# Performance work log

Measured on AMD Instinct MI355X. Metric: run time of the kernel, lower is better.

Reference implementation:

```python
"""Two-layer interleaved hybrid backbone block for a diffusion / flow-matching generator over latent tokens.

Inputs:
  x      (BATCH, SEQ, D_MODEL)      noisy latent tokens (flattened grid, row = t // GRID_W, col = t % GRID_W)
  c      (BATCH, D_MODEL)           per-sample conditioning vector (timestep + pooled condition)
  ctx    (BATCH, CTX_LEN, D_MODEL)  context tokens (un-noised prefix of the same trunk)
  c_ctx  (D_MODEL,)                 learned constant modulation vector for context tokens
  plus all learned parameters (stacked per layer / per mixer type).
Output:
  (BATCH, SEQ, D_MODEL) latent stream after DEPTH layers.

Layer i uses token mixer (i mod 2): 0 = windowed GQA with per-head sink logit (banded 128-blocks),
1 = differential attention (swept over 128-query blocks). Every layer is followed by a squared-ReLU MLP.
Post-normalisation with DeepNorm: x <- LayerNorm(alpha * x + gate * sublayer(modulate(x))).
"""
import math
import jax, jax.numpy as jnp
from jax import lax

D_MODEL = 1024
BATCH = 16
SEQ = 2048
DEPTH = 2

GRID_W = 64
CTX_LEN = 256
N_MIXERS = 2
BLOCK = 128
WINDOW = 128
HEAD_DIM = 64
A_HEADS = D_MODEL // HEAD_DIM
A_KV_HEADS = max(1, A_HEADS // 8)
B_HEADS = D_MODEL // (2 * HEAD_DIM)
D_FF = 4 * D_MODEL
N_MOD = 6
ROPE_BASE = 10000.0
LN_EPS = 1e-5
SUBLN_EPS = 1e-5
NEG_INF = -1e30
DEEPNORM_ALPHA = (2 * DEPTH) ** 0.25
DEEPNORM_BETA = (8 * DEPTH) ** -0.25
N_A_LAYERS = (DEPTH + 1) // 2
N_B_LAYERS = DEPTH // 2


def layer_norm(x, g, b):
    x32 = x.astype(jnp.float32)
    mu = jnp.mean(x32, axis=-1, keepdims=True)
    var = jnp.mean(jnp.square(x32 - mu), axis=-1, keepdims=True)
    return ((x32 - mu) * lax.rsqrt(var + LN_EPS) * g + b).astype(x.dtype)


def axial_rope_tables(L):
    rows = L // GRID_W
    row = jnp.repeat(jnp.arange(rows, dtype=jnp.float32), GRID_W)
    col = jnp.tile(jnp.arange(GRID_W, dtype=jnp.float32), rows)
    n_freq = HEAD_DIM // 4
    inv = ROPE_BASE ** (-jnp.arange(n_freq, dtype=jnp.float32) / n_freq)
    ang = jnp.concatenate([row[:, None] * inv, col[:, None] * inv], axis=-1)
    return jnp.cos(ang), jnp.sin(ang)


def apply_rope(x, cos, sin):
    L = x.shape[1]
    shp = (1, L) + (1,) * (x.ndim - 3) + (HEAD_DIM // 2,)
    cs = cos.reshape(shp).astype(x.dtype)
    sn = sin.reshape(shp).astype(x.dtype)
    x1, x2 = jnp.split(x, 2, axis=-1)
    return jnp.concatenate([x1 * cs - x2 * sn, x1 * sn + x2 * cs], axis=-1)


def softmax_with_sink(s, sink):
    m = jnp.maximum(jnp.max(s, axis=-1, keepdims=True), sink)
    p = jnp.exp(s - m)
    return p / (jnp.sum(p, axis=-1, keepdims=True) + jnp.exp(sink - m))


def window_gqa(hx, hc, wq, wk, wv, wo, sink, cos, sin, need_ctx):
    B, L, _ = hx.shape
    C = hc.shape[1]
    G = A_HEADS // A_KV_HEADS
    nb = L // BLOCK
    scale = HEAD_DIM ** -0.5
    q = apply_rope((hx @ wq).reshape(B, L, A_KV_HEADS, G, HEAD_DIM), cos, sin)
    k = apply_rope((hx @ wk).reshape(B, L, A_KV_HEADS, HEAD_DIM), cos, sin)
    v = (hx @ wv).reshape(B, L, A_KV_HEADS, HEAD_DIM)
    kc = (hc @ wk).reshape(B, C, A_KV_HEADS, HEAD_DIM)
    vc = (hc @ wv).reshape(B, C, A_KV_HEADS, HEAD_DIM)
    sink_f = sink.astype(jnp.float32).reshape(A_KV_HEADS, G, 1, 1)
    pad = ((0, 0), (BLOCK, BLOCK), (0, 0), (0, 0))
    kp = jnp.pad(k, pad)
    vp = jnp.pad(v, pad)
    qb = jnp.moveaxis(q.reshape(B, nb, BLOCK, A_KV_HEADS, G, HEAD_DIM), 1, 0)
    qi = jnp.arange(BLOCK)[:, None]
    kj = jnp.arange(3 * BLOCK)[None, :]
    rel = qi + BLOCK - kj

    def block_fn(args):
        n, qblk = args
        kblk = lax.dynamic_slice_in_dim(kp, n * BLOCK, 3 * BLOCK, axis=1)
        vblk = lax.dynamic_slice_in_dim(vp, n * BLOCK, 3 * BLOCK, axis=1)
        kpos = n * BLOCK - BLOCK + kj
        valid = (jnp.abs(rel) <= WINDOW) & (kpos >= 0) & (kpos < L)
        s_lat = jnp.einsum('bqhgd,bkhd->bhgqk', qblk, kblk).astype(jnp.float32) * scale
        s_lat = jnp.where(valid, s_lat, NEG_INF)
        s_ctx = jnp.einsum('bqhgd,bchd->bhgqc', qblk, kc).astype(jnp.float32) * scale
        p = softmax_with_sink(jnp.concatenate([s_lat, s_ctx], axis=-1), sink_f).astype(v.dtype)
        o = jnp.einsum('bhgqk,bkhd->bqhgd', p[..., :3 * BLOCK], vblk)
        return o + jnp.einsum('bhgqc,bchd->bqhgd', p[..., 3 * BLOCK:], vc)

    ob = lax.map(block_fn, (jnp.arange(nb), qb))
    out_x = jnp.moveaxis(ob, 0, 1).reshape(B, L, A_HEADS * HEAD_DIM) @ wo
    out_c = None
    if need_ctx:
        qc = (hc @ wq).reshape(B, C, A_KV_HEADS, G, HEAD_DIM)
        s = jnp.einsum('bqhgd,bkhd->bhgqk', qc, kc).astype(jnp.float32) * scale
        p = softmax_with_sink(s, sink_f).astype(vc.dtype)
        out_c = jnp.einsum('bhgqk,bkhd->bqhgd', p, vc).reshape(B, C, A_HEADS * HEAD_DIM) @ wo
    return out_x, out_c


def diff_attention(hx, hc, wq, wk, wv, wo, lq1, lk1, lq2, lk2, subln_g, lam_init, cos, sin, need_ctx):
    B, L, _ = hx.shape
    C = hc.shape[1]
    H, d = B_HEADS, HEAD_DIM
    nb = L // BLOCK
    scale = d ** -0.5
    q = apply_rope((hx @ wq).reshape(B, L, H, 2, d), cos, sin)
    k = apply_rope((hx @ wk).reshape(B, L, H, 2, d), cos, sin)
    v = (hx @ wv).reshape(B, L, H, 2 * d)
    kc = (hc @ wk).reshape(B, C, H, 2, d)
    vc = (hc @ wv).reshape(B, C, H, 2 * d)
    lam = (jnp.exp(jnp.sum((lq1 * lk1).astype(jnp.float32)))
           - jnp.exp(jnp.sum((lq2 * lk2).astype(jnp.float32))) + lam_init)
    k_all = jnp.concatenate([k, kc], axis=1)
    v_all = jnp.concatenate([v, vc], axis=1)

    def diff_weights(qblk, keys):
        s = jnp.einsum('bqhtd,bkhtd->bhtqk', qblk, keys).astype(jnp.float32) * scale
        p = jax.nn.softmax(s, axis=-1)
        return p[:, :, 0] - lam * p[:, :, 1]

    def block_fn(qblk):
        a = diff_weights(qblk, k_all).astype(v.dtype)
        return jnp.einsum('bhqk,bkhe->bqhe', a, v_all)

    qb = jnp.moveaxis(q.reshape(B, nb, BLOCK, H, 2, d), 1, 0)
    ob = lax.map(block_fn, qb)
    ox = jnp.moveaxis(ob, 0, 1).reshape(B, L, H, 2 * d)

    def head_out(o):
        n = o.shape[1]
        o32 = o.astype(jnp.float32)
        o32 = o32 * lax.rsqrt(jnp.mean(jnp.square(o32), axis=-1, keepdims=True) + SUBLN_EPS)
        o32 = o32 * subln_g * (1.0 - lam_init)
        return o32.astype(o.dtype).reshape(B, n, H * 2 * d) @ wo

    out_x = head_out(ox)
    out_c = None
    if need_ctx:
        qc = (hc @ wq).reshape(B, C, H, 2, d)
        a = diff_weights(qc, kc).astype(vc.dtype)
        out_c = head_out(jnp.einsum('bhqk,bkhe->bqhe', a, vc))
    return out_x, out_c


def sqrelu_mlp(h, w1, w2):
    return jnp.square(jax.nn.relu(h @ w1)) @ w2


def setup_inputs(seed: int = 0) -> dict:
    key = jax.random.key(seed)
    ks = jax.random.split(key, 32)
    D = D_MODEL
    f32 = jnp.float32

    def nrm(k, shape, fan_in, gain=1.0):
        return jax.random.normal(k, shape, f32) * (gain * fan_in ** -0.5)

    def small(k, shape, s):
        return jax.random.normal(k, shape, f32) * s

    return {
        'x': jax.random.normal(ks[0], (BATCH, SEQ, D), f32),
        'c': jax.random.normal(ks[1], (BATCH, D), f32),
        'ctx': jax.random.normal(ks[2], (BATCH, CTX_LEN, D), f32),
        'c_ctx': jax.random.normal(ks[3], (D,), f32),
        'w_ada': nrm(ks[4], (DEPTH, D, N_MOD * D), D, 0.5),
        'b_ada': small(ks[5], (DEPTH, N_MOD * D), 0.02),
        'ln1_g': 1.0 + small(ks[6], (DEPTH, D), 0.05),
        'ln1_b': small(ks[7], (DEPTH, D), 0.02),
        'ln2_g': 1.0 + small(ks[8], (DEPTH, D), 0.05),
        'ln2_b': small(ks[9], (DEPTH, D), 0.02),
        'a_wq': nrm(ks[10], (N_A_LAYERS, D, A_HEADS * HEAD_DIM), D),
        'a_wk': nrm(ks[11], (N_A_LAYERS, D, A_KV_HEADS * HEAD_DIM), D),
        'a_wv': nrm(ks[12], (N_A_LAYERS, D, A_KV_HEADS * HEAD_DIM), D),
        'a_wo': nrm(ks[13], (N_A_LAYERS, A_HEADS * HEAD_DIM, D), A_HEADS * HEAD_DIM, DEEPNORM_BETA),
        'a_sink': small(ks[14], (N_A_LAYERS, A_HEADS), 1.0),
        'b_wq': nrm(ks[15], (N_B_LAYERS, D, B_HEADS * 2 * HEAD_DIM), D),
        'b_wk': nrm(ks[16], (N_B_LAYERS, D, B_HEADS * 2 * HEAD_DIM), D),
        'b_wv': nrm(ks[17], (N_B_LAYERS, D, B_HEADS * 2 * HEAD_DIM), D),
        'b_wo': nrm(ks[18], (N_B_LAYERS, B_HEADS * 2 * HEAD_DIM, D), B_HEADS * 2 * HEAD_DIM, DEEPNORM_BETA),
        'b_lq1': small(ks[19], (N_B_LAYERS, HEAD_DIM), 0.1),
        'b_lk1': small(ks[20], (N_B_LAYERS, HEAD_DIM), 0.1),
        'b_lq2': small(ks[21], (N_B_LAYERS, HEAD_DIM), 0.1),
        'b_lk2': small(ks[22], (N_B_LAYERS, HEAD_DIM), 0.1),
        'b_subln_g': 1.0 + small(ks[23], (N_B_LAYERS, 2 * HEAD_DIM), 0.05),
        'mlp_w1': nrm(ks[24], (DEPTH, D, D_FF), D),
        'mlp_w2': nrm(ks[25], (DEPTH, D_FF, D), D_FF, DEEPNORM_BETA),
    }


def reference(x, c, ctx, c_ctx, w_ada, b_ada, ln1_g, ln1_b, ln2_g, ln2_b,
              a_wq, a_wk, a_wv, a_wo, a_sink,
              b_wq, b_wk, b_wv, b_wo, b_lq1, b_lk1, b_lq2, b_lk2, b_subln_g,
              mlp_w1, mlp_w2):
    L = x.shape[1]
    cos, sin = axial_rope_tables(L)
    alpha = DEEPNORM_ALPHA
    for i in range(DEPTH):
        need_ctx = i < DEPTH - 1
        mod_x = jax.nn.silu(c) @ w_ada[i] + b_ada[i]
        mod_c = jax.nn.silu(c_ctx) @ w_ada[i] + b_ada[i]
        sh1, sc1, g1, sh2, sc2, g2 = jnp.split(mod_x[:, None, :], N_MOD, axis=-1)
        csh1, csc1, cg1, csh2, csc2, cg2 = jnp.split(mod_c, N_MOD, axis=-1)
        hx = x * (1.0 + sc1) + sh1
        hc = ctx * (1.0 + csc1) + csh1
        j = i // N_MIXERS
        if i % N_MIXERS == 0:
            ax, ac = window_gqa(hx, hc, a_wq[j], a_wk[j], a_wv[j], a_wo[j], a_sink[j], cos, sin, need_ctx)
        else:
            lam_init = 0.8 - 0.6 * math.exp(-0.3 * i)
            ax, ac = diff_attention(hx, hc, b_wq[j], b_wk[j], b_wv[j], b_wo[j],
                                    b_lq1[j], b_lk1[j], b_lq2[j], b_lk2[j], b_subln_g[j],
                                    lam_init, cos, sin, need_ctx)
        x = layer_norm(alpha * x + g1 * ax, ln1_g[i], ln1_b[i])
        fx = sqrelu_mlp(x * (1.0 + sc2) + sh2, mlp_w1[i], mlp_w2[i])
        x = layer_norm(alpha * x + g2 * fx, ln2_g[i], ln2_b[i])
        if need_ctx:
            ctx = layer_norm(alpha * ctx + cg1 * ac, ln1_g[i], ln1_b[i])
            fc = sqrelu_mlp(ctx * (1.0 + csc2) + csh2, mlp_w1[i], mlp_w2[i])
            ctx = layer_norm(alpha * ctx + cg2 * fc, ln2_g[i], ln2_b[i])
    return x
```

## Files before the change

kernel.hip:

```cpp
#include <hip/hip_runtime.h>
#include <hip/hip_cooperative_groups.h>
#include <cstdio>
#include <cstdint>
namespace cg = cooperative_groups;

constexpr int NB = 16, SEQ = 2048, CTXL = 256, DM = 1024, FF = 4096;
constexpr int ML = NB * SEQ, MC = NB * CTXL, MT = ML + MC;
constexpr int NMODC = 6 * DM;
constexpr float LOG2E = 1.4426950408889634f;
constexpr float DN_ALPHA = 1.4142135623730951f;
constexpr float LAM_INIT = 0.35550906759096926f;

namespace pg8 {
#define PG8_LAS __attribute__((address_space(3)))
typedef unsigned short bf16_t;
typedef short bf16x8 __attribute__((ext_vector_type(8)));
typedef float f32x4 __attribute__((ext_vector_type(4)));
typedef unsigned u32x4 __attribute__((ext_vector_type(4)));
constexpr int BM = 256, BK = 64, HALF = 128, HTB = HALF * BK * 2  , STAGE_BYTES = 8 * HTB, NXCD = 8, WGM = 8;

__host__ __device__ __forceinline__ int lds_byte(int r, int c) { const int st = (r >> 4) * 2 + (c >> 5), rr = r & 15, cc = c & 31, ob = rr * 64 + cc * 2; return st * 1024 + (ob ^ (((ob >> 9) & 1) << 5)); }
__host__ __device__ __forceinline__ void stage_rc(int b, int& R, int& C) { const int st = b / 1024, sb = b % 1024, swz = sb ^ (((sb >> 9) & 1) << 5); R = (st >> 1) * 16 + swz / 64; C = (st & 1) * 32 + (swz % 64) / 2; }
__host__ __device__ __forceinline__ int perm32(int rho) { const int n = rho >> 4, i = rho & 15; return 8 * (i >> 2) + 4 * n + (i & 3); }

// ... 289 lines not shown
    asm volatile("s_waitcnt vmcnt(0)" ::: "memory");
    __syncthreads();
    if (threadIdx.x == 0) {
        unsigned* bar = b.bar;
        __builtin_amdgcn_s_waitcnt(0);
        unsigned nloc = b.st[0], nx = b.st[1];
        if (nloc == 0u) { xcd_barrier_complete(bar, b.x, nloc, nx); b.st[0] = nloc; b.st[1] = nx; }
        const unsigned old = xb_add(&bar[XB_XSUB(b.x)], 1u);
        const unsigned gen = old / nloc;
        if (old + 1u == (gen + 1u) * nloc) {
            __builtin_amdgcn_fence(__ATOMIC_RELEASE, "agent");
            asm volatile("s_waitcnt vmcnt(0)" ::: "memory");
            const unsigned og = xb_add(&bar[XB_TOP], 1u);
            const unsigned tg = og / nx;
            if (og + 1u == (tg + 1u) * nx) xb_add(&bar[XB_TOPGEN], 1u);
            else XB_SPIN(xb_ld(&bar[XB_TOPGEN]) == tg, bar);
            __builtin_amdgcn_fence(__ATOMIC_ACQUIRE, "agent");
            xb_add(&bar[XB_XGEN(b.x)], 1u);
            asm volatile("s_waitcnt vmcnt(0)" ::: "memory");
        } else {
            XB_SPIN(xb_ld(&bar[XB_XGEN(b.x)]) == gen, bar);
            __builtin_amdgcn_fence(__ATOMIC_ACQUIRE, "agent");
            asm volatile("s_waitcnt vmcnt(0)" ::: "memory");
        }
    }
    __syncthreads();
}


__device__ __forceinline__ unsigned pk2(float lo, float hi) { f32x2_t v = {lo, hi}; bf16x2_t b = __builtin_convertvector(v, bf16x2_t); return __builtin_bit_cast(unsigned, b); }
__device__ __forceinline__ float wave_sum(float v) {
#pragma unroll
    for (int o = 1; o < 64; o <<= 1) v += __shfl_xor(v, o);
    return v;
}
__device__ __forceinline__ float half_max(float m) { auto rr = __builtin_amdgcn_permlane32_swap(__float_as_uint(m), __float_as_uint(m), false, false); return fmaxf(__uint_as_float(rr[0]), __uint_as_float(rr[1])); }
__device__ __forceinline__ float half_sum(float m) { auto rr = __builtin_amdgcn_permlane32_swap(__float_as_uint(m), __float_as_uint(m), false, false); return __uint_as_float(rr[0]) + __uint_as_float(rr[1]); }
__device__ __forceinline__ s16x4 vtr(LAS const unsigned char* p) { typedef short v4i16_t __attribute__((ext_vector_type(4))); return __builtin_bit_cast(s16x4, __builtin_amdgcn_ds_read_tr16_b64_v4i16((LAS v4i16_t*)p)); }

__device__ __forceinline__ void phase_mods(const Params& P, LAS unsigned char* lds) {
    int tid_ = threadIdx.x; asm volatile("" : "+v"(tid_));
    const int tid = tid_, lane = tid & 63, wave = __builtin_amdgcn_readfirstlane(tid >> 6);
    float* mod = (float*)(P.ws + WS_MOD);
    if (blockIdx.x == gridDim.x - 1 && tid == 0) {
        float s1 = 0.f, s2 = 0.f;
        for (int i = 0; i < 64; ++i) { s1 += P.in[19][i] * P.in[20][i]; s2 += P.in[21][i] * P.in[22][i]; }
        ((float*)(P.ws + WS_MISC))[0] = __expf(s1) - __expf(s2) + LAM_INIT;
    }
    if (blockIdx.x >= 192) return;
    LAS float* S = (LAS float*)lds;
    LAS float* red = (LAS float*)(lds + 17 * 1024 * 4);
    for (int i = tid; i < 17 * 1024; i += 512) { const int r = i >> 10, k = i & 1023; const float v = r < 16 ? P.in[1][r * 1024 + k] : P.in[3][k]; S[i] = v / (1.f + __expf(-v)); }
    __syncthreads();
    for (int u = blockIdx.x; u < 192; u += gridDim.x) {
        const int l = u / 96, g = u % 96, n = g * 64 + lane;
        const float* W = P.in[4] + (size_t)l * DM * NMODC + n;
        float acc[17];
#pragma unroll
        for (int r = 0; r < 17; ++r) acc[r] = 0.f;
        const int k0 = wave * 128;
#pragma unroll 2
        for (int k = k0; k < k0 + 128; k += 4) {
            const float w0 = W[(size_t)k * NMODC], w1 = W[(size_t)(k + 1) * NMODC], w2 = W[(size_t)(k + 2) * NMODC], w3 = W[(size_t)(k + 3) * NMODC];
#pragma unroll
            for (int r = 0; r < 17; ++r) { const f32x4 s = *(const LAS f32x4*)(S + r * 1024 + k); acc[r] += (w0 * s.x + w1 * s.y) + (w2 * s.z + w3 * s.w); }
        }
#pragma unroll
        for (int r = 0; r < 17; ++r) red[(wave * 17 + r) * 64 + lane] = acc[r];
        __syncthreads();
        for (int idx = tid; idx < 17 * 64; idx += 512) { const int r = idx >> 6, ln = idx & 63; float s = 0.f;
#pragma unroll
            for (int w = 0; w < 8; ++w) s += red[(w * 17 + r) * 64 + ln];
            const int nn = g * 64 + ln; mod[(size_t)(l * 17 + r) * NMODC + nn] = s + P.in[5][l * NMODC + nn]; }
        __syncthreads();
    }
}
__device__ __forceinline__ unsigned f2bf(float f) { unsigned u = __builtin_bit_cast(unsigned, f); return (u + 0x7fffu + ((u >> 16) & 1u)) >> 16; }
__device__ __forceinline__ unsigned pk2i(float lo, float hi) { return f2bf(lo) | (f2bf(hi) << 16); }
__device__ __forceinline__ void transpose_item(const float* W, int K, int N, bf16_t* WT, int row_off, bool perm, LAS float* scr, int item, int lane) {
    const int nblk = N / 32, kb = item / nblk, nb = item % nblk, k0 = 64 * kb, n0 = 32 * nb;
    int sp = n0 + (lane & 31);
    if (perm) { const int p = sp & 63; sp = (sp & ~63) + 16 * (p >> 5) + 4 * ((p >> 3) & 3) + (p & 3) + 32 * ((p >> 2) & 1); }
#pragma unroll 8
    for (int i = 0; i < 32; ++i) { const int kk = 2 * i + (lane >> 5); scr[kk * 33 + (lane & 31)] = W[(size_t)(k0 + kk) * N + sp]; }
    asm volatile("s_waitcnt lgkmcnt(0)" ::: "memory");
    const int c = lane & 7;
#pragma unroll
    for (int j = 0; j < 4; ++j) { const int n = (lane >> 3) + 8 * j; const LAS float* s = scr + (8 * c) * 33 + n;
        u32x4 o; o.x = pk2i(s[0 * 33], s[1 * 33]); o.y = pk2i(s[2 * 33], s[3 * 33]); o.z = pk2i(s[4 * 33], s[5 * 33]); o.w = pk2i(s[6 * 33], s[7 * 33]);
        *(u32x4*)(WT + (size_t)(row_off + n0 + n) * K + k0 + 8 * c) = o; }
    asm volatile("s_waitcnt lgkmcnt(0)" ::: "memory");
}
__device__ __forceinline__ void phase_weights(const Params& P, LAS unsigned char* lds) {
    int tid_ = threadIdx.x; asm volatile("" : "+v"(tid_));
    const int lane = tid_ & 63, wave = __builtin_amdgcn_readfirstlane(tid_ >> 6);
    LAS float* scr = (LAS float*)(lds + wave * 16384);
    const int gw = blockIdx.x * 8 + wave, NGW = gridDim.x * 8;
    unsigned char* ws = P.ws;
    constexpr int I_DD = 16 * 32, I_DK0 = 16 * 4, I_1 = 16 * 128, I_2 = 64 * 32;
    constexpr int NITEMS = (I_DD + 2 * I_DK0 + I_DD + I_1 + I_2) + (4 * I_DD + I_1 + I_2);
    for (int it = gw; it < NITEMS; it += NGW) {
        int r = it;
#define TR_ITEM(cnt, W, K, N, WT, roff, perm) if (r < (cnt)) { transpose_item((W), (K), (N), (bf16_t*)(ws + (WT)), (roff), (perm), scr, r, lane); continue; } r -= (cnt);
        TR_ITEM(I_DD,  P.in[10], DM, DM,  WS_WQKV0, 0, true)
        TR_ITEM(I_DK0, P.in[11], DM, 128, WS_WQKV0, DM, true)
        TR_ITEM(I_DK0, P.in[12], DM, 128, WS_WQKV0, DM + 128, false)
        TR_ITEM(I_DD,  P.in[13], DM, DM,  WS_WO0, 0, false)
        TR_ITEM(I_1,   P.in[24], DM, FF,  WS_W10, 0, false)
        TR_ITEM(I_2,   P.in[25], FF, DM,  WS_W20, 0, false)
        TR_ITEM(I_DD,  P.in[15], DM, DM,  WS_WQKV1, 0, true)
        TR_ITEM(I_DD,  P.in[16], DM, DM,  WS_WQKV1, DM, true)
        TR_ITEM(I_DD,  P.in[17], DM, DM,  WS_WQKV1, 2 * DM, false)
        TR_ITEM(I_DD,  P.in[18], DM, DM,  WS_WO1, 0, false)
        TR_ITEM(I_1,   P.in[24] + (size_t)DM * FF, DM, FF, WS_W11, 0, false)
        TR_ITEM(I_2,   P.in[25] + (size_t)FF * DM, FF, DM, WS_W21, 0, false)
#undef TR_ITEM
    }
}
template <bool DO_LN>
__device__ __forceinline__ void row_phase(int nrows, const float* srcL, const float* srcC, float* dstL, float* dstC, const float* lng, const float* lnb,
                                          const float* modl  , int sh_chunk, int sc_chunk, bf16_t* HB) {
    int tid_ = threadIdx.x; asm volatile("" : "+v"(tid_));
    const int lane = tid_ & 63, wave = __builtin_amdgcn_readfirstlane(tid_ >> 6);
    const int gw = blockIdx.x * 8 + wave, NGW = gridDim.x * 8;
    for (int row = gw; row < nrows; row += NGW) {
        const bool latent = row < ML;
        const size_t roff = latent ? (size_t)row * DM : (size_t)(row - ML) * DM;
        const f32x4* xr = (const f32x4*)((latent ? srcL : srcC) + roff) + lane;
        f32x4 v[4];
#pragma unroll
        for (int j = 0; j < 4; ++j) v[j] = xr[64 * j];
        if (DO_LN) {
            float s = 0.f;
#pragma unroll
            for (int j = 0; j < 4; ++j) s += (v[j].x + v[j].y) + (v[j].z + v[j].w);
            const float mean = wave_sum(s) * (1.f / DM); float s2 = 0.f;
#pragma unroll
            for (int j = 0; j < 4; ++j) { v[j] = v[j] - mean; s2 += (v[j].x * v[j].x + v[j].y * v[j].y) + (v[j].z * v[j].z + v[j].w * v[j].w); }
            const float rstd = 1.f / sqrtf(wave_sum(s2) * (1.f / DM) + 1e-5f);
            f32x4* yr = (f32x4*)((latent ? dstL : dstC) + roff) + lane;
#pragma unroll
            for (int j = 0; j < 4; ++j) { const f32x4 g = ((const f32x4*)lng)[lane + 64 * j], b = ((const f32x4*)lnb)[lane + 64 * j]; v[j] = v[j] * rstd * g + b; yr[64 * j] = v[j]; }
        }
        if (HB) {
            const float* mrow = modl + (size_t)(latent ? (row >> 11) : 16) * NMODC;
            u32x2* hr = (u32x2*)(HB + (size_t)row * DM) + lane;
#pragma unroll
            for (int j = 0; j < 4; ++j) { const f32x4 sh = ((const f32x4*)(mrow + sh_chunk * DM))[lane + 64 * j], sc = ((const f32x4*)(mrow + sc_chunk * DM))[lane + 64 * j];
                const f32x4 h = v[j] * (sc + 1.0f) + sh; u32x2 w; w.x = pk2(h.x, h.y); w.y = pk2(h.z, h.w); hr[64 * j] = w; }
        }
    }
}
#define MFMA32(a, b, c) __builtin_amdgcn_mfma_f32_32x32x16_bf16((a), (b), (c), 0, 0, 0)
template <int ND>
__device__ __forceinline__ void softmax_tile(f32x16& p0, f32x16& p1, float& m, float& l, f32x16 (&o)[ND], bf16x8 (&pb)[2][2]) {
    float mx = fmaxf(p0[0], p1[0]);
#pragma unroll
    for (int i = 1; i < 16; ++i) mx = fmaxf(mx, fmaxf(p0[i], p1[i]));
    mx = half_max(mx);
    const float mnew = fmaxf(m, mx);
    const float alpha = __builtin_amdgcn_exp2f(m - mnew);
    m = mnew;
    float rs = 0.f;
#pragma unroll
    for (int i = 0; i < 16; ++i) { p0[i] = __builtin_amdgcn_exp2f(p0[i] - mnew); p1[i] = __builtin_amdgcn_exp2f(p1[i] - mnew); rs += p0[i] + p1[i]; }
    l = l * alpha + rs;
#pragma unroll
    for (int d = 0; d < ND; ++d) o[d] = o[d] * alpha;
#pragma unroll
    for (int s = 0; s < 2; ++s) {
        u32x4 w0, w1;
        w0.x = pk2(p0[8 * s + 0], p0[8 * s + 1]); w0.y = pk2(p0[8 * s + 2], p0[8 * s + 3]); w0.z = pk2(p0[8 * s + 4], p0[8 * s + 5]); w0.w = pk2(p0[8 * s + 6], p0[8 * s + 7]);
        w1.x = pk2(p1[8 * s + 0], p1[8 * s + 1]); w1.y = pk2(p1[8 * s + 2], p1[8 * s + 3]); w1.z = pk2(p1[8 * s + 4], p1[8 * s + 5]); w1.w = pk2(p1[8 * s + 6], p1[8 * s + 7]);
        pb[0][s] = __builtin_bit_cast(bf16x8, w0); pb[1][s] = __builtin_bit_cast(bf16x8, w1);
    }
}
template <int ND, int VS>
__device__ __forceinline__ void pv_tile(f32x16 (&o)[ND], const bf16x8 (&pb)[2][2], LAS const unsigned char* vb, int voff) {
#pragma unroll
    for (int kt = 0; kt < 2; ++kt)
#pragma unroll
        for (int s = 0; s < 2; ++s)
#pragma unroll
            for (int d0 = 0; d0 < ND; ++d0) {
                LAS const unsigned char* a = vb + voff + (kt * 32 + s * 16) * VS + d0 * 64;
                const s16x4 lo = vtr(a), hi4 = vtr(a + 8 * VS);
                const bf16x8 vf = {lo[0], lo[1], lo[2], lo[3], hi4[0], hi4[1], hi4[2], hi4[3]};
                o[d0] = MFMA32(vf, pb[kt][s], o[d0]);
            }
}

__device__ __forceinline__ void attn_window_phase(const Params& P, LAS unsigned char* lds) {
    constexpr int KS = 144, VS = 192, STAGE = 64 * KS + 64 * VS;
    int tid_ = threadIdx.x; asm volatile("" : "+v"(tid_));
    const int tid = tid_, lane = tid & 63, wave = __builtin_amdgcn_readfirstlane(tid >> 6), r = lane & 31, hi = lane >> 5;
    const bf16_t* Q = (const bf16_t*)(P.ws + WS_Q); const bf16_t* Kg = (const bf16_t*)(P.ws + WS_K); const bf16_t* Vg = (const bf16_t*)(P.ws + WS_V);
    bf16_t* AO = (bf16_t*)(P.ws + WS_AO);
    const int voff = (4 * hi + ((lane & 15) >> 2)) * VS + (16 * ((lane >> 4) & 1) + 4 * (lane & 3)) * 2;
    const int lkey = tid >> 3, lch = tid & 7;
    for (int u = blockIdx.x; u < 2304; u += gridDim.x) {
        int b, hk, sb; bool isctx;
        if (u < 2048) { const int c = u & 255, i = u >> 8; b = i * 2 + (c & 1); hk = (c >> 1) & 1; sb = c >> 2; isctx = false; }
        else { const int c = u - 2048; b = c & 15; hk = (c >> 4) & 1; sb = c >> 5; isctx = true; }
        const int q0 = sb * 32;
        const int qrow0 = isctx ? ML + b * CTXL + q0 : b * SEQ + q0;
        int klo = 0, nlat = 0;
        if (!isctx) { klo = (q0 - 128 > 0 ? q0 - 128 : 0) & ~63; int khi = (q0 + 160 + 63) & ~63; if (khi > SEQ) khi = SEQ; nlat = (khi - klo) >> 6; }
        const int nt = nlat + 4;
        const int h = hk * 8 + wave;
        bf16x8 qf[4];
        { const bf16_t* qp = Q + (size_t)(qrow0 + r) * DM + h * 64 + 8 * hi;
#pragma unroll
          for (int d0 = 0; d0 < 4; ++d0) qf[d0] = *(const bf16x8*)(qp + d0 * 16); }
        float m = P.in[14][h] * LOG2E, l = hi ? 0.f : 1.f;
        f32x16 o[2];
#pragma unroll
        for (int d = 0; d < 2; ++d)
#pragma unroll
            for (int i = 0; i < 16; ++i) o[d][i] = 0.f;
        u32x4 kreg, vreg;
#define TILE_ROW0(t) ((t) < nlat ? b * SEQ + klo + (t) * 64 : ML + b * CTXL + ((t) - nlat) * 64)
#define LOAD_TILE0(t) do { const size_t go = (size_t)(TILE_ROW0(t) + lkey) * 128 + hk * 64 + lch * 8; kreg = *(const u32x4*)(Kg + go); vreg = *(const u32x4*)(Vg + go); } while (0)
#define STORE_TILE0(st) do { *(LAS u32x4*)((st) + lkey * KS + lch * 16) = kreg; *(LAS u32x4*)((st) + 64 * KS + lkey * VS + lch * 16) = vreg; } while (0)
        LOAD_TILE0(0); STORE_TILE0(lds); __syncthreads();
        for (int t = 0; t < nt; ++t) {
            LAS unsigned char* st = lds + (t & 1) * STAGE;
            if (t + 1 < nt) LOAD_TILE0(t + 1);
            f32x16 p0, p1;
#pragma unroll
            for (int i = 0; i < 16; ++i) { p0[i] = 0.f; p1[i] = 0.f; }
#pragma unroll
            for (int d0 = 0; d0 < 4; ++d0) {
                const bf16x8 k0 = *(const LAS bf16x8*)(st + r * KS + d0 * 32 + hi * 16), k1 = *(const LAS bf16x8*)(st + (32 + r) * KS + d0 * 32 + hi * 16);
                p0 = MFMA32(k0, qf[d0], p0); p1 = MFMA32(k1, qf[d0], p1);
            }
            if (t < nlat) {
                const int dbase = klo + t * 64 + 4 * hi - (q0 + r);
#pragma unroll
                for (int i = 0; i < 16; ++i) { const int d = dbase + (i & 3) + 8 * (i >> 2);
                    if (d > 128 || d < -128) p0[i] = -1e30f;
                    if (d + 32 > 128 || d + 32 < -128) p1[i] = -1e30f; }
            }
            bf16x8 pb[2][2];
            softmax_tile<2>(p0, p1, m, l, o, pb);
            pv_tile<2, VS>(o, pb, st + 64 * KS, voff);
            if (t + 1 < nt) STORE_TILE0(lds + ((t + 1) & 1) * STAGE);
            __syncthreads();
        }
#undef TILE_ROW0
#undef LOAD_TILE0
#undef STORE_TILE0
        const float inv = 1.f / half_sum(l);
        bf16_t* op = AO + (size_t)(qrow0 + r) * DM + h * 64 + 4 * hi;
#pragma unroll
        for (int d0 = 0; d0 < 2; ++d0)
#pragma unroll
            for (int tq = 0; tq < 4; ++tq) { u32x2 w; w.x = pk2(o[d0][4 * tq] * inv, o[d0][4 * tq + 1] * inv); w.y = pk2(o[d0][4 * tq + 2] * inv, o[d0][4 * tq + 3] * inv);
                *(u32x2*)(op + d0 * 32 + 8 * tq) = w; }
    }
}

__device__ __forceinline__ void attn_diff_phase(const Params& P, LAS unsigned char* lds) {
    constexpr int KS = 272, VS = 320, STAGE = 64 * KS + 64 * VS;
    int tid_ = threadIdx.x; asm volatile("" : "+v"(tid_));
    const int tid = tid_, lane = tid & 63, wave = __builtin_amdgcn_readfirstlane(tid >> 6), r = lane & 31, hi = lane >> 5;
    const int tmap = wave >> 2, sq = wave & 3;
    const bf16_t* Q = (const bf16_t*)(P.ws + WS_Q); const bf16_t* Kg = (const bf16_t*)(P.ws + WS_K); const bf16_t* Vg = (const bf16_t*)(P.ws + WS_V);
    bf16_t* AO = (bf16_t*)(P.ws + WS_AO);
    const float lam = ((const float*)(P.ws + WS_MISC))[0];
    const float* subg = P.in[23];
    const int voff = (4 * hi + ((lane & 15) >> 2)) * VS + (16 * ((lane >> 4) & 1) + 4 * (lane & 3)) * 2;
    const int lkey = tid >> 4, lch = tid & 15;
    LAS float* xch = (LAS float*)lds;
    for (int u = blockIdx.x; u < 2048; u += gridDim.x) {
        const int c = u & 255, i = u >> 8; const int h = c & 7, qb = (c >> 3) & 15, b = i * 2 + (c >> 7);
        const int qrow0 = b * SEQ + qb * 128 + sq * 32;
        bf16x8 qf[4];
        { const bf16_t* qp = Q + (size_t)(qrow0 + r) * DM + (h * 2 + tmap) * 64 + 8 * hi;
#pragma unroll
          for (int d0 = 0; d0 < 4; ++d0) qf[d0] = *(const bf16x8*)(qp + d0 * 16); }
        float m = -1e30f, l = 0.f;
        f32x16 o[4];
#pragma unroll
        for (int d = 0; d < 4; ++d)
#pragma unroll
            for (int i2 = 0; i2 < 16; ++i2) o[d][i2] = 0.f;
        u32x4 kreg[2], vreg[2];
#define TILE_ROW1(t) ((t) < 32 ? b * SEQ + (t) * 64 : ML + b * CTXL + ((t) - 32) * 64)
#define LOAD_TILE1(t) do { const size_t go = (size_t)(TILE_ROW1(t) + lkey) * DM + h * 128 + lch * 8; kreg[0] = *(const u32x4*)(Kg + go); vreg[0] = *(const u32x4*)(Vg + go); \
                           kreg[1] = *(const u32x4*)(Kg + go + 32 * DM); vreg[1] = *(const u32x4*)(Vg + go + 32 * DM); } while (0)
#define STORE_TILE1(st) do { *(LAS u32x4*)((st) + lkey * KS + lch * 16) = kreg[0]; *(LAS u32x4*)((st) + (lkey + 32) * KS + lch * 16) = kreg[1]; \
                             *(LAS u32x4*)((st) + 64 * KS + lkey * VS + lch * 16) = vreg[0]; *(LAS u32x4*)((st) + 64 * KS + (lkey + 32) * VS + lch * 16) = vreg[1]; } while (0)
        LOAD_TILE1(0); STORE_TILE1(lds); __syncthreads();
        for (int t = 0; t < 36; ++t) {
            LAS unsigned char* st = lds + (t & 1) * STAGE;
            if (t + 1 < 36) LOAD_TILE1(t + 1);
            f32x16 p0, p1;
#pragma unroll
            for (int i2 = 0; i2 < 16; ++i2) { p0[i2] = 0.f; p1[i2] = 0.f; }
#pragma unroll
            for (int d0 = 0; d0 < 4; ++d0) {
                const bf16x8 k0 = *(const LAS bf16x8*)(st + r * KS + tmap * 128 + d0 * 32 + hi * 16), k1 = *(const LAS bf16x8*)(st + (32 + r) * KS + tmap * 128 + d0 * 32 + hi * 16);
                p0 = MFMA32(k0, qf[d0], p0); p1 = MFMA32(k1, qf[d0], p1);
            }
            bf16x8 pb[2][2];
            softmax_tile<4>(p0, p1, m, l, o, pb);
            pv_tile<4, VS>(o, pb, st + 64 * KS, voff);
            if (t + 1 < 36) STORE_TILE1(lds + ((t + 1) & 1) * STAGE);
            __syncthreads();
        }
#undef TILE_ROW1
#undef LOAD_TILE1
#undef STORE_TILE1
        const float inv = (tmap ? lam : 1.f) / half_sum(l);
        if (tmap == 1) {
#pragma unroll
            for (int d0 = 0; d0 < 4; ++d0)
#pragma unroll
                for (int i2 = 0; i2 < 16; ++i2) xch[(sq * 64 + d0 * 16 + i2) * 64 + lane] = o[d0][i2] * inv;
        }
        __syncthreads();
        if (tmap == 0) {
            float ss = 0.f;
#pragma unroll
            for (int d0 = 0; d0 < 4; ++d0)
#pragma unroll
                for (int i2 = 0; i2 < 16; ++i2) { const float v = o[d0][i2] * inv - xch[(sq * 64 + d0 * 16 + i2) * 64 + lane]; o[d0][i2] = v; ss += v * v; }
            ss = half_sum(ss);
            const float rs = (1.f - LAM_INIT) / sqrtf(ss * (1.f / 128.f) + 1e-5f);
            bf16_t* op = AO + (size_t)(qrow0 + r) * DM + h * 128 + 4 * hi;
#pragma unroll
            for (int d0 = 0; d0 < 4; ++d0)
#pragma unroll
                for (int tq = 0; tq < 4; ++tq) { const f32x4 g = *(const f32x4*)(subg + d0 * 32 + 8 * tq + 4 * hi);
                    u32x2 w; w.x = pk2(o[d0][4 * tq] * rs * g.x, o[d0][4 * tq + 1] * rs * g.y); w.y = pk2(o[d0][4 * tq + 2] * rs * g.z, o[d0][4 * tq + 3] * rs * g.w);
                    *(u32x2*)(op + d0 * 32 + 8 * tq) = w; }
        }
        __syncthreads();
    }
}
__global__ void __launch_bounds__(512) fwd_megakernel(Params P) {
    extern __shared__ __attribute__((aligned(16))) unsigned char lds_raw[];
    LAS unsigned char* lds = (LAS unsigned char*)lds_raw;
    cg::grid_group grid = cg::this_grid();
    unsigned char* ws = P.ws;
    float* mod = (float*)(ws + WS_MOD);
    float* XC = (float*)(ws + WS_XC);
    bf16_t* HB = (bf16_t*)(ws + WS_HB);
    bf16_t* Qb = (bf16_t*)(ws + WS_Q); bf16_t* Kb = (bf16_t*)(ws + WS_K); bf16_t* Vb = (bf16_t*)(ws + WS_V); bf16_t* AO = (bf16_t*)(ws + WS_AO);
    bf16_t* HM = (bf16_t*)(ws + WS_HMID);
    const int G = gridDim.x, bid = blockIdx.x;

    unsigned* barw = (unsigned*)(ws + WS_BAR);
    if (bid == 0) for (int i = threadIdx.x; i < XCD_BAR_WORDS; i += 512) barw[i] = 0u;
    if (threadIdx.x < 2) ((LAS unsigned*)(lds + LDS_BARST))[threadIdx.x] = 0u;
    phase_mods(P, lds);
    __syncthreads();
    phase_weights(P, lds);
    grid.sync();
    const XcdBarrier bar = xcd_barrier_post(barw, (volatile LAS unsigned*)(lds + LDS_BARST));
#define GRID_SYNC() xcd_barrier(bar)
    row_phase<false>(MT, P.in[0], P.in[2], nullptr, nullptr, nullptr, nullptr, mod, 0, 1, HB);
    GRID_SYNC();

    for (int layer = 0; layer < 2; ++layer) {
        const int Mrows = layer == 0 ? MT : ML;
        const float* modl = mod + (size_t)layer * 17 * NMODC;
        {
            const int KW = layer == 0 ? 128 : DM;
            pg8::Gemm g{HB, (const bf16_t*)(ws + (layer == 0 ? WS_WQKV0 : WS_WQKV1)), MT, DM + 2 * KW, DM};
            pg8::StaticOrder S; S.init(g.M, g.N, G, bid);
            pg8::EpiQKV E{Qb, Kb, Vb, KW, 0.125f * LOG2E};
            pg8::gemm_phase<pg8::EpiQKV, pg8::StaticOrder, true, true>(lds, g, S, E);
        }
        GRID_SYNC();
        if (layer == 0) attn_window_phase(P, lds); else attn_diff_phase(P, lds);
        GRID_SYNC();
        {
            pg8::Gemm g{AO, (const bf16_t*)(ws + (layer == 0 ? WS_WO0 : WS_WO1)), Mrows, DM, DM};
            pg8::StaticOrder S; S.init(g.M, g.N, G, bid);
            pg8::EpiResid E{layer == 0 ? P.in[0] : P.out, layer == 0 ? P.in[2] : XC, P.out, XC, modl + 2 * DM};
            pg8::gemm_phase<pg8::EpiResid, pg8::StaticOrder, true, true>(lds, g, S, E);
        }
        GRID_SYNC();
        row_phase<true>(Mrows, P.out, XC, P.out, XC, P.in[6] + layer * DM, P.in[7] + layer * DM, modl, 3, 4, HB);
        GRID_SYNC();
        {
            pg8::Gemm g{HB, (const bf16_t*)(ws + (layer == 0 ? WS_W10 : WS_W11)), Mrows, FF, DM};
            pg8::StaticOrder S; S.init(g.M, g.N, G, bid);
            pg8::EpiRelu2 E{HM, FF};
            pg8::gemm_phase<pg8::EpiRelu2, pg8::StaticOrder, true, true>(lds, g, S, E);
        }
        GRID_SYNC();
        {
            pg8::Gemm g{HM, (const bf16_t*)(ws + (layer == 0 ? WS_W20 : WS_W21)), Mrows, DM, FF};
            pg8::StaticOrder S; S.init(g.M, g.N, G, bid);
            pg8::EpiResid E{P.out, XC, P.out, XC, modl + 5 * DM};
            pg8::gemm_phase<pg8::EpiResid, pg8::StaticOrder, true, true>(lds, g, S, E);
        }
        GRID_SYNC();
        row_phase<true>(Mrows, P.out, XC, P.out, XC, P.in[8] + layer * DM, P.in[9] + layer * DM, modl + 17 * NMODC, 0, 1, layer == 0 ? HB : nullptr);
        if (layer == 0) GRID_SYNC();
    }
}

extern "C" void kernel_launch(void* const* d_in, const int* in_sizes, int n_in, void* d_out, int out_size, void* d_ws, size_t ws_size, hipStream_t stream) {
    static int grid_blocks = 0;
    if (grid_blocks == 0) {
        if (n_in != 26 || out_size != ML * DM || ws_size < WS_END) { fprintf(stderr, "kernel_launch: unexpected shapes (n_in %d out %d ws %zu)\n", n_in, out_size, ws_size); grid_blocks = -1; return; }
        int dev = 0, cus = 0, per_cu = 0;
        hipGetDevice(&dev);
        hipDeviceGetAttribute(&cus, hipDeviceAttributeMultiprocessorCount, dev);
        hipFuncSetAttribute((const void*)fwd_megakernel, hipFuncAttributeMaxDynamicSharedMemorySize, LDS_BYTES);
        hipOccupancyMaxActiveBlocksPerMultiprocessor(&per_cu, (const void*)fwd_megakernel, 512, LDS_BYTES);
        if (per_cu < 1) { fprintf(stderr, "kernel_launch: occupancy query reports %d blocks per CU\n", per_cu); per_cu = 1; }
        grid_blocks = cus * per_cu;
        (void)hipGetLastError();
    }
    if (grid_blocks < 0) return;
    Params p{};
    for (int i = 0; i < 26; ++i) p.in[i] = (const float*)d_in[i];
    p.out = (float*)d_out; p.ws = (unsigned char*)d_ws;
    void* args[] = {&p};
    hipError_t e = hipLaunchCooperativeKernel((const void*)fwd_megakernel, dim3(grid_blocks), dim3(512), args, LDS_BYTES, stream);
    if (e != hipSuccess) fprintf(stderr, "cooperative launch failed: %s (grid %d)\n", hipGetErrorString(e), grid_blocks);
}
```

Baseline: 3.064 ms.

## Pipeline attention tiles three-deep with lazy softmax rescale and interleaved PV loads

New measurement: 2.886 ms. 5.8% less time.

```diff
diff --git a/kernel.hip b/kernel.hip
--- a/kernel.hip
+++ b/kernel.hip
@@ -465,21 +465,28 @@
     }
 }
 #define MFMA32(a, b, c) __builtin_amdgcn_mfma_f32_32x32x16_bf16((a), (b), (c), 0, 0, 0)
-template <int ND>
-__device__ __forceinline__ void softmax_tile(f32x16& p0, f32x16& p1, float& m, float& l, f32x16 (&o)[ND], bf16x8 (&pb)[2][2]) {
-    float mx = fmaxf(p0[0], p1[0]);
-#pragma unroll
-    for (int i = 1; i < 16; ++i) mx = fmaxf(mx, fmaxf(p0[i], p1[i]));
-    mx = half_max(mx);
-    const float mnew = fmaxf(m, mx);
-    const float alpha = __builtin_amdgcn_exp2f(m - mnew);
-    m = mnew;
+__device__ __forceinline__ float max3f(float a, float b, float c) { float r; asm("v_max3_f32 %0, %1, %2, %3" : "=v"(r) : "v"(a), "v"(b), "v"(c)); return r; }
+__device__ __forceinline__ float max2f(float a, float b) { float r; asm("v_max_f32_e32 %0, %1, %2" : "=v"(r) : "v"(a), "v"(b)); return r; }
+__device__ __forceinline__ float half_max2(float m) { auto rr = __builtin_amdgcn_permlane32_swap(__float_as_uint(m), __float_as_uint(m), false, false); return max2f(__uint_as_float(rr[0]), __uint_as_float(rr[1])); }
+template <int ND, bool NEXT>
+__device__ __forceinline__ void softmax_tile(f32x16& p0, f32x16& p1, f32x16& n0, f32x16& n1, f32x16& negm, float& m, float& l, f32x16 (&o)[ND], bf16x8 (&pb)[2][2], bool first) {
+    float a = max3f(p0[0], p0[1], p1[0]), b = max3f(p0[2], p0[3], p1[1]); a = max3f(a, p1[2], p1[3]);
+#pragma unroll
+    for (int i = 4; i < 16; i += 4) { a = max3f(a, p0[i], p0[i + 1]); b = max3f(b, p0[i + 2], p0[i + 3]); a = max3f(a, p1[i], p1[i + 1]); b = max3f(b, p1[i + 2], p1[i + 3]); }
+    const float mx = half_max2(max2f(a, b));
+    if (first || __builtin_amdgcn_ballot_w64(mx > 8.0f) != 0ull) {
+        const float up = first ? mx : max2f(mx, 0.f);
+        if (!first) { const float alpha = __builtin_amdgcn_exp2f(-up); l *= alpha;
+#pragma unroll
+            for (int d = 0; d < ND; ++d) o[d] = o[d] * alpha; }
+        m += up;
+        p0 = p0 - up; p1 = p1 - up; negm = negm - up;
+        if (NEXT) { n0 = n0 - up; n1 = n1 - up; }
+    }
     float rs = 0.f;
 #pragma unroll
-    for (int i = 0; i < 16; ++i) { p0[i] = __builtin_amdgcn_exp2f(p0[i] - mnew); p1[i] = __builtin_amdgcn_exp2f(p1[i] - mnew); rs += p0[i] + p1[i]; }
-    l = l * alpha + rs;
-#pragma unroll
-    for (int d = 0; d < ND; ++d) o[d] = o[d] * alpha;
+    for (int i = 0; i < 16; ++i) { p0[i] = __builtin_amdgcn_exp2f(p0[i]); p1[i] = __builtin_amdgcn_exp2f(p1[i]); rs += p0[i] + p1[i]; }
+    l += rs;
 #pragma unroll
     for (int s = 0; s < 2; ++s) {
         u32x4 w0, w1;
@@ -488,19 +495,30 @@
         pb[0][s] = __builtin_bit_cast(bf16x8, w0); pb[1][s] = __builtin_bit_cast(bf16x8, w1);
     }
 }
+#define SCHED_FENCE() __builtin_amdgcn_sched_barrier(0)
 template <int ND, int VS>
-__device__ __forceinline__ void pv_tile(f32x16 (&o)[ND], const bf16x8 (&pb)[2][2], LAS const unsigned char* vb, int voff) {
-#pragma unroll
-    for (int kt = 0; kt < 2; ++kt)
-#pragma unroll
-        for (int s = 0; s < 2; ++s)
-#pragma unroll
-            for (int d0 = 0; d0 < ND; ++d0) {
-                LAS const unsigned char* a = vb + voff + (kt * 32 + s * 16) * VS + d0 * 64;
-                const s16x4 lo = vtr(a), hi4 = vtr(a + 8 * VS);
-                const bf16x8 vf = {lo[0], lo[1], lo[2], lo[3], hi4[0], hi4[1], hi4[2], hi4[3]};
-                o[d0] = MFMA32(vf, pb[kt][s], o[d0]);
-            }
+__device__ __forceinline__ void pv_load(s16x4 (&v)[2][2], LAS const unsigned char* vb, int voff, int g) {
+    const int ks = g / (ND / 2), dh = g % (ND / 2);
+    LAS const unsigned char* a = vb + voff + ((ks >> 1) * 32 + (ks & 1) * 16) * VS + dh * 128;
+#pragma unroll
+    for (int j = 0; j < 2; ++j) { v[j][0] = vtr(a + j * 64); v[j][1] = vtr(a + 8 * VS + j * 64); }
+}
+template <int ND>
+__device__ __forceinline__ void pv_mma(f32x16 (&o)[ND], const s16x4 (&v)[2][2], const bf16x8 (&pb)[2][2], int g) {
+    const int ks = g / (ND / 2), dh = g % (ND / 2);
+#pragma unroll
+    for (int j = 0; j < 2; ++j) { const bf16x8 vf = {v[j][0][0], v[j][0][1], v[j][0][2], v[j][0][3], v[j][1][0], v[j][1][1], v[j][1][2], v[j][1][3]};
+        o[2 * dh + j] = MFMA32(vf, pb[ks >> 1][ks & 1], o[2 * dh + j]); }
+}
+template <int ND, int VS>
+__device__ __forceinline__ void pv_rest(f32x16 (&o)[ND], s16x4 (&vA)[2][2], const bf16x8 (&pb)[2][2], LAS const unsigned char* vb, int voff) {
+    s16x4 vB[2][2];
+#pragma unroll
+    for (int g = 0; g < 2 * ND; g += 2) {
+        pv_load<ND, VS>(vB, vb, voff, g + 1); SCHED_FENCE(); pv_mma<ND>(o, vA, pb, g); SCHED_FENCE();
+        if (g + 2 < 2 * ND) { pv_load<ND, VS>(vA, vb, voff, g + 2); SCHED_FENCE(); }
+        pv_mma<ND>(o, vB, pb, g + 1); SCHED_FENCE();
+    }
 }
 
 __device__ __forceinline__ void attn_window_phase(const Params& P, LAS unsigned char* lds) {
@@ -526,43 +544,49 @@
 #pragma unroll
           for (int d0 = 0; d0 < 4; ++d0) qf[d0] = *(const bf16x8*)(qp + d0 * 16); }
         float m = P.in[14][h] * LOG2E, l = hi ? 0.f : 1.f;
-        f32x16 o[2];
-#pragma unroll
-        for (int d = 0; d < 2; ++d)
-#pragma unroll
-            for (int i = 0; i < 16; ++i) o[d][i] = 0.f;
+        f32x16 o[2], negm;
+#pragma unroll
+        for (int i = 0; i < 16; ++i) { o[0][i] = 0.f; o[1][i] = 0.f; negm[i] = -m; }
         u32x4 kreg, vreg;
 #define TILE_ROW0(t) ((t) < nlat ? b * SEQ + klo + (t) * 64 : ML + b * CTXL + ((t) - nlat) * 64)
 #define LOAD_TILE0(t) do { const size_t go = (size_t)(TILE_ROW0(t) + lkey) * 128 + hk * 64 + lch * 8; kreg = *(const u32x4*)(Kg + go); vreg = *(const u32x4*)(Vg + go); } while (0)
 #define STORE_TILE0(st) do { *(LAS u32x4*)((st) + lkey * KS + lch * 16) = kreg; *(LAS u32x4*)((st) + 64 * KS + lkey * VS + lch * 16) = vreg; } while (0)
-        LOAD_TILE0(0); STORE_TILE0(lds); __syncthreads();
+#define QK_TILE0(st, a0, a1) do { _Pragma("unroll") for (int d0 = 0; d0 < 4; ++d0) { \
+                const bf16x8 k0 = *(const LAS bf16x8*)((st) + r * KS + d0 * 32 + hi * 16), k1 = *(const LAS bf16x8*)((st) + (32 + r) * KS + d0 * 32 + hi * 16); \
+                a0 = MFMA32(k0, qf[d0], d0 == 0 ? negm : a0); a1 = MFMA32(k1, qf[d0], d0 == 0 ? negm : a1); } } while (0)
+        LOAD_TILE0(0); STORE_TILE0(lds); LOAD_TILE0(1); STORE_TILE0(lds + STAGE); __syncthreads();
+        f32x16 pc0, pc1;
+        QK_TILE0(lds, pc0, pc1);
+        int oc = 0, on = STAGE, ow = 2 * STAGE;
         for (int t = 0; t < nt; ++t) {
-            LAS unsigned char* st = lds + (t & 1) * STAGE;
-            if (t + 1 < nt) LOAD_TILE0(t + 1);
-            f32x16 p0, p1;
-#pragma unroll
-            for (int i = 0; i < 16; ++i) { p0[i] = 0.f; p1[i] = 0.f; }
-#pragma unroll
-            for (int d0 = 0; d0 < 4; ++d0) {
-                const bf16x8 k0 = *(const LAS bf16x8*)(st + r * KS + d0 * 32 + hi * 16), k1 = *(const LAS bf16x8*)(st + (32 + r) * KS + d0 * 32 + hi * 16);
-                p0 = MFMA32(k0, qf[d0], p0); p1 = MFMA32(k1, qf[d0], p1);
-            }
+            if (t + 2 < nt) LOAD_TILE0(t + 2);
+            f32x16 pn0, pn1;
+            QK_TILE0(lds + on, pn0, pn1);
+            s16x4 vA[2][2];
+            pv_load<2, VS>(vA, lds + oc + 64 * KS, voff, 0); SCHED_FENCE();
             if (t < nlat) {
-                const int dbase = klo + t * 64 + 4 * hi - (q0 + r);
-#pragma unroll
-                for (int i = 0; i < 16; ++i) { const int d = dbase + (i & 3) + 8 * (i >> 2);
-                    if (d > 128 || d < -128) p0[i] = -1e30f;
-                    if (d + 32 > 128 || d + 32 < -128) p1[i] = -1e30f; }
+                const int D = klo + t * 64 - q0;
+                const int dbase = D + 4 * hi - r;
+                if (D < -97 || D > 65) {
+#pragma unroll
+                    for (int i = 0; i < 16; ++i) { const int d = dbase + (i & 3) + 8 * (i >> 2);
+                        if (d > 128 || d < -128) pc0[i] = -1e30f;
+                        if (d + 32 > 128 || d + 32 < -128) pc1[i] = -1e30f; }
+                }
             }
             bf16x8 pb[2][2];
-            softmax_tile<2>(p0, p1, m, l, o, pb);
-            pv_tile<2, VS>(o, pb, st + 64 * KS, voff);
-            if (t + 1 < nt) STORE_TILE0(lds + ((t + 1) & 1) * STAGE);
+            softmax_tile<2, true>(pc0, pc1, pn0, pn1, negm, m, l, o, pb, false);
+            SCHED_FENCE();
+            pv_rest<2, VS>(o, vA, pb, lds + oc + 64 * KS, voff);
+            if (t + 2 < nt) STORE_TILE0(lds + ow);
             __syncthreads();
+            pc0 = pn0; pc1 = pn1;
+            const int tmpo = oc; oc = on; on = ow; ow = tmpo;
         }
 #undef TILE_ROW0
 #undef LOAD_TILE0
 #undef STORE_TILE0
+#undef QK_TILE0
         const float inv = 1.f / half_sum(l);
         bf16_t* op = AO + (size_t)(qrow0 + r) * DM + h * 64 + 4 * hi;
 #pragma unroll
@@ -585,6 +609,7 @@
     const int voff = (4 * hi + ((lane & 15) >> 2)) * VS + (16 * ((lane >> 4) & 1) + 4 * (lane & 3)) * 2;
     const int lkey = tid >> 4, lch = tid & 15;
     LAS float* xch = (LAS float*)lds;
+    if (tmap == 0) __builtin_amdgcn_s_setprio(1);
     for (int u = blockIdx.x; u < 2048; u += gridDim.x) {
         const int c = u & 255, i = u >> 8; const int h = c & 7, qb = (c >> 3) & 15, b = i * 2 + (c >> 7);
         const int qrow0 = b * SEQ + qb * 128 + sq * 32;
@@ -592,36 +617,41 @@
         { const bf16_t* qp = Q + (size_t)(qrow0 + r) * DM + (h * 2 + tmap) * 64 + 8 * hi;
 #pragma unroll
           for (int d0 = 0; d0 < 4; ++d0) qf[d0] = *(const bf16x8*)(qp + d0 * 16); }
-        float m = -1e30f, l = 0.f;
-        f32x16 o[4];
-#pragma unroll
-        for (int d = 0; d < 4; ++d)
-#pragma unroll
-            for (int i2 = 0; i2 < 16; ++i2) o[d][i2] = 0.f;
+        float m = 0.f, l = 0.f;
+        f32x16 o[4], negm;
+#pragma unroll
+        for (int i2 = 0; i2 < 16; ++i2) { negm[i2] = 0.f;
+#pragma unroll
+            for (int d = 0; d < 4; ++d) o[d][i2] = 0.f; }
         u32x4 kreg[2], vreg[2];
 #define TILE_ROW1(t) ((t) < 32 ? b * SEQ + (t) * 64 : ML + b * CTXL + ((t) - 32) * 64)
 #define LOAD_TILE1(t) do { const size_t go = (size_t)(TILE_ROW1(t) + lkey) * DM + h * 128 + lch * 8; kreg[0] = *(const u32x4*)(Kg + go); vreg[0] = *(const u32x4*)(Vg + go); \
                            kreg[1] = *(const u32x4*)(Kg + go + 32 * DM); vreg[1] = *(const u32x4*)(Vg + go + 32 * DM); } while (0)
 #define STORE_TILE1(st) do { *(LAS u32x4*)((st) + lkey * KS + lch * 16) = kreg[0]; *(LAS u32x4*)((st) + (lkey + 32) * KS + lch * 16) = kreg[1]; \
                              *(LAS u32x4*)((st) + 64 * KS + lkey * VS + lch * 16) = vreg[0]; *(LAS u32x4*)((st) + 64 * KS + (lkey + 32) * VS + lch * 16) = vreg[1]; } while (0)
-        LOAD_TILE1(0); STORE_TILE1(lds); __syncthreads();
+#define QK_TILE1(st, a0, a1) do { _Pragma("unroll") for (int d0 = 0; d0 < 4; ++d0) { \
+                const bf16x8 k0 = *(const LAS bf16x8*)((st) + r * KS + tmap * 128 + d0 * 32 + hi * 16), k1 = *(const LAS bf16x8*)((st) + (32 + r) * KS + tmap * 128 + d0 * 32 + hi * 16); \
+                a0 = MFMA32(k0, qf[d0], d0 == 0 ? negm : a0); a1 = MFMA32(k1, qf[d0], d0 == 0 ? negm : a1); } } while (0)
+        LOAD_TILE1(0); STORE_TILE1(lds); LOAD_TILE1(1); STORE_TILE1(lds + STAGE); __syncthreads();
+        f32x16 pc0, pc1;
+        QK_TILE1(lds, pc0, pc1);
+        int oc = 0, on = STAGE, ow = 2 * STAGE;
         for (int t = 0; t < 36; ++t) {
-            LAS unsigned char* st = lds + (t & 1) * STAGE;
-            if (t + 1 < 36) LOAD_TILE1(t + 1);
-            f32x16 p0, p1;
-#pragma unroll
-            for (int i2 = 0; i2 < 16; ++i2) { p0[i2] = 0.f; p1[i2] = 0.f; }
-#pragma unroll
-            for (int d0 = 0; d0 < 4; ++d0) {
-                const bf16x8 k0 = *(const LAS bf16x8*)(st + r * KS + tmap * 128 + d0 * 32 + hi * 16), k1 = *(const LAS bf16x8*)(st + (32 + r) * KS + tmap * 128 + d0 * 32 + hi * 16);
-                p0 = MFMA32(k0, qf[d0], p0); p1 = MFMA32(k1, qf[d0], p1);
-            }
+            if (t + 2 < 36) LOAD_TILE1(t + 2);
+            f32x16 pn0, pn1;
+            QK_TILE1(lds + on, pn0, pn1);
             bf16x8 pb[2][2];
-            softmax_tile<4>(p0, p1, m, l, o, pb);
-            pv_tile<4, VS>(o, pb, st + 64 * KS, voff);
-            if (t + 1 < 36) STORE_TILE1(lds + ((t + 1) & 1) * STAGE);
+            softmax_tile<4, true>(pc0, pc1, pn0, pn1, negm, m, l, o, pb, t == 0);
+            SCHED_FENCE();
+            s16x4 vA[2][2];
+            pv_load<4, VS>(vA, lds + oc + 64 * KS, voff, 0);
+            pv_rest<4, VS>(o, vA, pb, lds + oc + 64 * KS, voff);
+            if (t + 2 < 36) STORE_TILE1(lds + ow);
             __syncthreads();
-        }
+            pc0 = pn0; pc1 = pn1;
+            const int tmpo = oc; oc = on; on = ow; ow = tmpo;
+        }
+#undef QK_TILE1
 #undef TILE_ROW1
 #undef LOAD_TILE1
 #undef STORE_TILE1
@@ -651,6 +681,7 @@
         }
         __syncthreads();
     }
+    __builtin_amdgcn_s_setprio(0);
 }
 __global__ void __launch_bounds__(512) fwd_megakernel(Params P) {
     extern __shared__ __attribute__((aligned(16))) unsigned char lds_raw[];
@@ -671,8 +702,8 @@
     __syncthreads();
     phase_weights(P, lds);
     grid.sync();
-    const XcdBarrier bar = xcd_barrier_post(barw, (volatile LAS unsigned*)(lds + LDS_BARST));
-#define GRID_SYNC() xcd_barrier(bar)
+    (void)xcd_barrier_post(barw, (volatile LAS unsigned*)(lds + LDS_BARST));
+#define GRID_SYNC() do { XcdBarrier bar_; bar_.bar = (unsigned*)(P.ws + WS_BAR); bar_.x = xb_xcc_id(); bar_.st = (volatile LAS unsigned*)(lds + LDS_BARST); xcd_barrier(bar_); } while (0)
     row_phase<false>(MT, P.in[0], P.in[2], nullptr, nullptr, nullptr, nullptr, mod, 0, 1, HB);
     GRID_SYNC();
 
```
